# Performance work log

Hardware: AMD Instinct MI355X
Metric: run time of the kernel (lower is better)

## Reference

```python
import jax, jax.numpy as jnp
from jax import lax
import numpy as np

D_MODEL = 1024
BATCH = 16
SEQ = 256
DEPTH = 1
DEC_BATCH = 4
DEC_SEQ = 2048

GRID_W = 64
RET_HEADS = 4
RET_DK = 128
RET_DV = 256
RET_CHUNK = 128
HG_HEADS = 8
HG_DK = 128
HG_DV = 128
HG_CHUNK = 32
D_FF = 2816
N_MOD = 9
ROPE_BASE = 10000.0
EPS = 1e-6
RET_QK = RET_HEADS * RET_DK
RET_V = RET_HEADS * RET_DV
HG_KW = HG_HEADS * HG_DK
HG_VW = HG_HEADS * HG_DV
SPLITS = (RET_QK, RET_QK, RET_V, RET_V, HG_KW, HG_KW, HG_KW, HG_VW, HG_VW, D_MODEL, D_MODEL)
IN_WIDTH = sum(SPLITS)


def rms_norm(x, w):
    xf = x.astype(jnp.float32)
    y = xf * lax.rsqrt(jnp.mean(xf * xf, axis=-1, keepdims=True) + EPS)
    return (y * w.astype(jnp.float32)).astype(x.dtype)


def head_rms(x):
    return x * lax.rsqrt(jnp.mean(x * x, axis=-1, keepdims=True) + EPS)


def modulate(x, shift, scale):
    return x * (1.0 + scale) + shift


def swiglu(h, w13, w2):
    a, b = jnp.split(h @ w13, 2, axis=-1)
    return (jax.nn.silu(a) * b) @ w2


def rope_2d(x, n_tokens):
    rows = n_tokens // GRID_W
    r, cl = jnp.meshgrid(jnp.arange(rows), jnp.arange(GRID_W), indexing='ij')
    r = r.reshape(-1).astype(jnp.float32)
    cl = cl.reshape(-1).astype(jnp.float32)
    half = x.shape[-1] // 2
    quarter = half // 2
    inv_freq = ROPE_BASE ** (-jnp.arange(quarter, dtype=jnp.float32) / quarter)

    def rot(xh, pos):
        ang = pos[:, None] * inv_freq[None, :]
        cos = jnp.cos(ang)[None, :, None, :]
        sin = jnp.sin(ang)[None, :, None, :]
        x1, x2 = jnp.split(xh, 2, axis=-1)
        return jnp.concatenate([x1 * cos - x2 * sin, x2 * cos + x1 * sin], axis=-1)

    return jnp.concatenate([rot(x[..., :half], r), rot(x[..., half:], cl)], axis=-1)


def to_chunks(x, chunk):
    b, n = x.shape[:2]
    return x.reshape(b, n // chunk, chunk, *x.shape[2:]).swapaxes(0, 1)


def from_chunks(y):
    n, b, chunk = y.shape[:3]
    return y.swapaxes(0, 1).reshape(b, n * chunk, *y.shape[3:])


def retention_scan(q, k, v, log_g, s0):
    C = RET_CHUNK
    idx = jnp.arange(C, dtype=jnp.float32)
    diff = idx[:, None] - idx[None, :]
    causal = diff >= 0
    dmat = jnp.where(causal[None], jnp.exp(jnp.where(causal, diff, 0.0)[None] * log_g[:, None, None]), 0.0)
    q_dec = jnp.exp((idx + 1.0)[:, None] * log_g[None, :])
    k_dec = jnp.exp((C - 1.0 - idx)[:, None] * log_g[None, :])
    c_dec = jnp.exp(C * log_g)

    def step(s, inp):
        qc, kc, vc = inp
        scores = jnp.einsum('bihd,bjhd->bhij', qc, kc) * dmat[None]
        o = (jnp.einsum('bhij,bjhe->bihe', scores, vc)
             + jnp.einsum('bihd,bhde->bihe', qc * q_dec[None, :, :, None], s))
        s = c_dec[None, :, None, None] * s + jnp.einsum('bjhd,bjhe->bhde', kc * k_dec[None, :, :, None], vc)
        return s, o

    s_fin, o = lax.scan(step, s0, (to_chunks(q, C), to_chunks(k, C), to_chunks(v, C)))
    return from_chunks(o), s_fin


def gla_scan(q, k, v, log_f, s0):
    C = HG_CHUNK
    tri = jnp.tril(jnp.ones((C, C), dtype=bool))[None, :, :, None, None]

    def step(s, inp):
        qc, kc, vc, gc = inp
        b = jnp.cumsum(gc, axis=1)
        diff = b[:, :, None] - b[:, None, :]
        dec = jnp.where(tri, jnp.exp(jnp.where(tri, diff, 0.0)), 0.0)
        a = jnp.einsum('bthk,bshk,btshk->bhts', qc, kc, dec)
        o = jnp.einsum('bhts,bshv->bthv', a, vc) + jnp.einsum('bthk,bhkv->bthv', qc * jnp.exp(b), s)
        b_last = b[:, -1]
        s = (jnp.exp(b_last)[..., None] * s
             + jnp.einsum('bshk,bshv->bhkv', kc * jnp.exp(b_last[:, None] - b), vc))
        return s, o

    s_fin, o = lax.scan(step, s0, (to_chunks(q, C), to_chunks(k, C), to_chunks(v, C), to_chunks(log_f, C)))
    return from_chunks(o), s_fin


def flip(t):
    return jnp.flip(t, axis=1)


def mixer(h, s0_ret, s0_hg, use_rope, lp):
    f32 = jnp.float32
    B, L, _ = h.shape
    proj = h @ lp['w_in']
    cuts = np.cumsum(SPLITS)[:-1].tolist()
    rq, rk, rv, rg, hq, hff, hfb, hi, hog, gr, gh = jnp.split(proj, cuts, axis=-1)

    rq = rq.reshape(B, L, RET_HEADS, RET_DK).astype(f32)
    rk = rk.reshape(B, L, RET_HEADS, RET_DK).astype(f32)
    rv = rv.reshape(B, L, RET_HEADS, RET_DV).astype(f32)
    if use_rope:
        rq = rope_2d(rq, L)
        rk = rope_2d(rk, L)
    rk = rk * (RET_DK ** -0.5)
    log_gam = jax.nn.log_sigmoid(lp['ret_decay'].astype(f32))
    of, sf = retention_scan(rq, rk, rv, log_gam[0], s0_ret[:, 0])
    ob, sb = retention_scan(flip(rq), flip(rk), flip(rv), log_gam[1], s0_ret[:, 1])
    o_ret = head_rms(of + flip(ob)).reshape(B, L, RET_V) * jax.nn.silu(rg.astype(f32))
    y_ret = o_ret.astype(h.dtype) @ lp['w_ret_proj']

    q = jax.nn.silu(hq.reshape(B, L, HG_HEADS, HG_DK).astype(f32)) * (HG_DK ** -0.5)
    iv = hi.reshape(B, L, HG_HEADS, HG_DV).astype(f32)
    lb = lp['lb'].reshape(2, HG_HEADS, HG_DK)
    f_f = lb[0] + (1.0 - lb[0]) * jax.nn.sigmoid(hff.reshape(B, L, HG_HEADS, HG_DK).astype(f32))
    f_b = lb[1] + (1.0 - lb[1]) * jax.nn.sigmoid(hfb.reshape(B, L, HG_HEADS, HG_DK).astype(f32))
    of2, sf2 = gla_scan(q, 1.0 - f_f, iv, jnp.log(f_f), s0_hg[:, 0])
    ob2, sb2 = gla_scan(flip(q), flip(1.0 - f_b), flip(iv), flip(jnp.log(f_b)), s0_hg[:, 1])
    o_hg = head_rms(of2 + flip(ob2)) * lp['hg_norm_w'].astype(f32).reshape(HG_HEADS, HG_DV)
    o_hg = o_hg.reshape(B, L, HG_VW) * jax.nn.silu(hog.astype(f32))
    y_hg = o_hg.astype(h.dtype) @ lp['w_hg_proj']

    merged = jax.nn.sigmoid(gr) * y_ret + jax.nn.sigmoid(gh) * y_hg
    out = merged @ lp['w_o']
    return out, jnp.stack([sf, sb], axis=1), jnp.stack([sf2, sb2], axis=1)


def trunk_layer(x, mod, s0_ret, s0_hg, use_rope, lp):
    sh1, sc1, g1, sh2, sc2, g2, sh3, sc3, g3 = jnp.split(mod, N_MOD, axis=-1)
    nw = lp['norm_w']
    x = x + 0.5 * g1 * swiglu(modulate(rms_norm(x, nw[0]), sh1, sc1), lp['ffn1_w13'], lp['ffn1_w2'])
    mix, s_ret, s_hg = mixer(modulate(rms_norm(x, nw[1]), sh2, sc2), s0_ret, s0_hg, use_rope, lp)
    x = x + g2 * mix
    x = x + 0.5 * g3 * swiglu(modulate(rms_norm(x, nw[2]), sh3, sc3), lp['ffn2_w13'], lp['ffn2_w2'])
    return x, s_ret, s_hg


def setup_inputs(seed: int = 0) -> dict:
    key = jax.random.key(seed)
    ks = jax.random.split(key, 24)
    f32 = jnp.float32

    def nrm(k, shape, scale):
        return jax.random.normal(k, shape, f32) * scale

    ret_base = jnp.asarray(np.log(2.0 ** (5.0 + np.arange(RET_HEADS)) - 1.0), f32)
    return {
        'x_prompt': nrm(ks[0], (BATCH, SEQ, D_MODEL), 1.0),
        'x_sample': nrm(ks[1], (DEC_BATCH, DEC_SEQ, D_MODEL), 1.0),
        'state_ret': nrm(ks[2], (DEC_BATCH, DEPTH, 2, RET_HEADS, RET_DK, RET_DV), 0.5),
        'state_hgrn': nrm(ks[3], (DEC_BATCH, DEPTH, 2, HG_HEADS, HG_DK, HG_DV), 0.5),
        'c': nrm(ks[4], (DEC_BATCH, D_MODEL), 1.0),
        'c_ctx': nrm(ks[5], (D_MODEL,), 1.0),
        'ada_w': nrm(ks[6], (DEPTH, D_MODEL, N_MOD * D_MODEL), 0.5 * D_MODEL ** -0.5),
        'ada_b': nrm(ks[7], (DEPTH, N_MOD * D_MODEL), 0.01),
        'norm_w': 1.0 + nrm(ks[8], (DEPTH, 3, D_MODEL), 0.01),
        'ffn1_w13': nrm(ks[9], (DEPTH, D_MODEL, 2 * D_FF), D_MODEL ** -0.5),
        'ffn1_w2': nrm(ks[10], (DEPTH, D_FF, D_MODEL), D_FF ** -0.5),
        'ffn2_w13': nrm(ks[11], (DEPTH, D_MODEL, 2 * D_FF), D_MODEL ** -0.5),
        'ffn2_w2': nrm(ks[12], (DEPTH, D_FF, D_MODEL), D_FF ** -0.5),
        'w_in': nrm(ks[13], (DEPTH, D_MODEL, IN_WIDTH), D_MODEL ** -0.5),
        'ret_decay': ret_base[None, None, :] + nrm(ks[14], (DEPTH, 2, RET_HEADS), 0.1),
        'hg_lb_logits': nrm(ks[15], (2, DEPTH + 1, HG_KW), 0.1),
        'hg_norm_w': 1.0 + nrm(ks[16], (DEPTH, HG_VW), 0.01),
        'w_ret_proj': nrm(ks[17], (DEPTH, RET_V, D_MODEL), RET_V ** -0.5),
        'w_hg_proj': nrm(ks[18], (DEPTH, HG_VW, D_MODEL), HG_VW ** -0.5),
        'w_o': nrm(ks[19], (DEPTH, D_MODEL, D_MODEL), D_MODEL ** -0.5),
        'final_norm_w': 1.0 + nrm(ks[20], (D_MODEL,), 0.01),
    }


def reference(x_prompt, x_sample, state_ret, state_hgrn, c, c_ctx, ada_w, ada_b, norm_w,
              ffn1_w13, ffn1_w2, ffn2_w13, ffn2_w2, w_in, ret_decay, hg_lb_logits, hg_norm_w,
              w_ret_proj, w_hg_proj, w_o, final_norm_w):
    f32 = jnp.float32
    lb_all = jnp.cumsum(jax.nn.softmax(hg_lb_logits.astype(f32), axis=1), axis=1)
    bp = x_prompt.shape[0]
    zero_ret = jnp.zeros((bp, 2, RET_HEADS, RET_DK, RET_DV), f32)
    zero_hg = jnp.zeros((bp, 2, HG_HEADS, HG_DK, HG_DV), f32)
    xp, xs = x_prompt, x_sample
    new_ret, new_hg = [], []
    for l in range(DEPTH):
        lp = {
            'norm_w': norm_w[l], 'ffn1_w13': ffn1_w13[l], 'ffn1_w2': ffn1_w2[l],
            'ffn2_w13': ffn2_w13[l], 'ffn2_w2': ffn2_w2[l], 'w_in': w_in[l],
            'ret_decay': ret_decay[l], 'lb': lb_all[:, l], 'hg_norm_w': hg_norm_w[l],
            'w_ret_proj': w_ret_proj[l], 'w_hg_proj': w_hg_proj[l], 'w_o': w_o[l],
        }
        mod_ctx = (jax.nn.silu(c_ctx) @ ada_w[l] + ada_b[l])[None, None, :]
        mod_lat = (jax.nn.silu(c) @ ada_w[l] + ada_b[l])[:, None, :]
        xp, s_ret, s_hg = trunk_layer(xp, mod_ctx, zero_ret, zero_hg, False, lp)
        new_ret.append(s_ret)
        new_hg.append(s_hg)
        xs, _, _ = trunk_layer(xs, mod_lat, state_ret[:, l].astype(f32), state_hgrn[:, l].astype(f32), True, lp)
    y_prompt = rms_norm(xp, final_norm_w)
    y_sample = rms_norm(xs, final_norm_w)
    new_state_ret = jnp.stack(new_ret, axis=1).astype(x_prompt.dtype)
    new_state_hgrn = jnp.stack(new_hg, axis=1).astype(x_prompt.dtype)
    return (y_prompt, y_sample, new_state_ret, new_state_hgrn)
```

## Files before the change

kernel.hip:

```cpp
#include <hip/hip_runtime.h>
#include <hip/hip_cooperative_groups.h>
#include <cstdint>
#include <cstdio>
namespace cg = cooperative_groups;

#define DEVI __device__ __forceinline__
#define LAS __attribute__((address_space(3)))
#define GAS __attribute__((address_space(1)))

constexpr int D = 1024, MP = 4096, MS = 8192, MT = 12288, FF = 2816, NPROJ = 8192, NMOD = 9 * 1024;
constexpr int PASS_ROWS = 4096;
constexpr float EPS = 1e-6f;
constexpr int C_RQ = 0, C_RK = 512, C_RV = 1024, C_RG = 2048, C_HQ = 3072, C_GF = 4096, C_GB = 5120, C_HI = 6144, C_HOG = 7168;
constexpr int W_GR = 8192, WIN_N = 10240;
constexpr float QK_SCALE = 0.08838834764831845f;

constexpr size_t MiB = 1u << 20;
constexpr size_t WS_MOD = 0;
constexpr size_t WS_LB = 192 * 1024;
constexpr size_t WS_ROPE = 200 * 1024;
constexpr size_t WS_W13A = 1 * MiB, WS_W2A = 12 * MiB, WS_W13B = 18 * MiB, WS_W2B = 29 * MiB;
constexpr size_t WS_WIN = 35 * MiB, WS_WG = 51 * MiB, WS_WR = 55 * MiB, WS_WH = 57 * MiB, WS_WO = 59 * MiB;
constexpr size_t WS_H = 61 * MiB;
constexpr size_t WS_ORET = 85 * MiB, WS_OHG = 109 * MiB;
constexpr size_t WS_PROJ = 133 * MiB;
constexpr size_t WS_ST = 199 * MiB;

typedef unsigned short bf16_t;
typedef float f32x4 __attribute__((ext_vector_type(4)));
typedef float f32x2 __attribute__((ext_vector_type(2)));
typedef unsigned u32x4 __attribute__((ext_vector_type(4)));
typedef unsigned u32x2 __attribute__((ext_vector_type(2)));
typedef short bf16x8 __attribute__((ext_vector_type(8)));

// ... 39 lines not shown
        int wgid = (int)L; { const int q = nwg / NXCD, r = nwg % NXCD, xcd = wgid % NXCD, off = wgid / NXCD; wgid = (xcd < r ? xcd * (q + 1) : r * (q + 1) + (xcd - r) * q) + off; }
        const int nig = WGM * nN, gid = wgid / nig, fm = gid * WGM, gsz = (nM - fm) < WGM ? (nM - fm) : WGM;
        u.pm = fm + ((wgid % nig) % gsz); u.pn = (wgid % nig) / gsz; return true;
    }
    __device__ __forceinline__ void a_ready(const Unit&) const {}
    __device__ __forceinline__ void done(const Unit&) const {}
};


struct EpiSwiglu {
    static constexpr bool PERM = true, AFTER_DRAIN = false, HAS_MID = false;
    bf16_t* act;
    __device__ __forceinline__ void mid(f32x4 (&)[2][2][4][2], const Unit&, int, int, int, int) const {}
    __device__ __forceinline__ void operator()(const f32x4 (&acc)[2][2][4][2], const Unit& u, int wr, int wc, int fr, int fq) const {
        const int row0 = u.pm * BM + wr * 64 + fr, col0 = u.pn * 128 + wc * 32 + 8 * fq;
#pragma unroll
        for (int ai = 0; ai < 2; ++ai)
#pragma unroll
            for (int m = 0; m < 4; ++m) {
                float v[8];
#pragma unroll
                for (int n = 0; n < 2; ++n)
#pragma unroll
                    for (int e = 0; e < 4; ++e) { const float a = acc[ai][0][m][n][e], b = acc[ai][1][m][n][e]; v[n * 4 + e] = a / (1.0f + __expf(-a)) * b; }
                u32x4 w; w.x = ::pk2(v[0], v[1]); w.y = ::pk2(v[2], v[3]); w.z = ::pk2(v[4], v[5]); w.w = ::pk2(v[6], v[7]);
                *(u32x4*)(act + (size_t)(row0 + ai * HALF + m * 16) * 2816 + col0) = w;
            }
    }
};
struct EpiResid {
    static constexpr bool PERM = false, AFTER_DRAIN = false, HAS_MID = false;
    const float* xp; const float* xs; float* out; const float* mod; int gidx; float scale;
    __device__ __forceinline__ void mid(f32x4 (&)[2][2][4][2], const Unit&, int, int, int, int) const {}
    __device__ __forceinline__ void operator()(const f32x4 (&acc)[2][2][4][2], const Unit& u, int wr, int wc, int fr, int fq) const {
        const int rowt = u.pm * BM, row0 = rowt + wr * 64 + fr, col0 = u.pn * BM + wc * 32 + 4 * fq;
        const float* gate = mod + (size_t)(rowt < 4096 ? 0 : 1 + ((rowt - 4096) >> 11)) * 9216 + gidx * 1024;
        const float* xb = rowt < 4096 ? xp : xs - (size_t)4096 * 1024;
#pragma unroll
        for (int bj = 0; bj < 2; ++bj)
#pragma unroll
            for (int n = 0; n < 2; ++n) {
                const int c = col0 + bj * HALF + n * 16;
                const f32x4 g4 = *(const f32x4*)(gate + c) * scale;
#pragma unroll
                for (int ai = 0; ai < 2; ++ai)
#pragma unroll
                    for (int m = 0; m < 4; ++m) { const size_t off = (size_t)(row0 + ai * HALF + m * 16) * 1024 + c;
// ... 7 lines not shown
    __device__ __forceinline__ void mid(f32x4 (&)[2][2][4][2], const Unit&, int, int, int, int) const {}
    __device__ __forceinline__ void operator()(const f32x4 (&acc)[2][2][4][2], const Unit& u, int wr, int wc, int fr, int fq) const {
        const int row0 = u.pm * BM + wr * 64 + fr;
        if (u.pn < 4) {
            const int hh = wc >> 1, part = wc & 1, i0 = 8 * fq;
            const float sc = u.pn >= 2 ? 0.08838834764831845f : 1.0f;
#pragma unroll
            for (int ai = 0; ai < 2; ++ai)
#pragma unroll
                for (int m = 0; m < 4; ++m) {
                    const int row = row0 + ai * HALF + m * 16;
                    float cs[8], sn[8];
                    if (pass > 0) { const int t = row & 2047; const int pos = part ? (t & 63) : (t >> 6);
                        const f32x4* rp = (const f32x4*)(rope + (size_t)(pos * 32 + i0) * 2);
#pragma unroll
                        for (int q = 0; q < 4; ++q) { const f32x4 r4 = rp[q]; cs[2 * q] = r4[0]; sn[2 * q] = r4[1]; cs[2 * q + 1] = r4[2]; sn[2 * q + 1] = r4[3]; } }
                    else {
#pragma unroll
                        for (int q = 0; q < 8; ++q) { cs[q] = 1.0f; sn[q] = 0.0f; } }
                    float y1[8], y2[8];
#pragma unroll
                    for (int e = 0; e < 8; ++e) { const float x1 = acc[ai][0][m][e >> 2][e & 3], x2 = acc[ai][1][m][e >> 2][e & 3];
                        y1[e] = (x1 * cs[e] - x2 * sn[e]) * sc; y2[e] = (x2 * cs[e] + x1 * sn[e]) * sc; }
                    bf16_t* dst = PR + (size_t)row * 8192 + u.pn * BM + 128 * hh + 64 * part + i0;
                    u32x4 w; w.x = ::pk2(y1[0], y1[1]); w.y = ::pk2(y1[2], y1[3]); w.z = ::pk2(y1[4], y1[5]); w.w = ::pk2(y1[6], y1[7]);
                    *(u32x4*)dst = w;
                    w.x = ::pk2(y2[0], y2[1]); w.y = ::pk2(y2[2], y2[3]); w.z = ::pk2(y2[4], y2[5]); w.w = ::pk2(y2[6], y2[7]);
                    *(u32x4*)(dst + 32) = w;
                }
        } else {
            const int seg = u.pn >> 2;
#pragma unroll
            for (int bj = 0; bj < 2; ++bj) {
                const int col = u.pn * BM + bj * HALF + wc * 32 + 8 * fq;
                float l[8];
                if (seg == 4 || seg == 5) {
                    const f32x4 l0 = *(const f32x4*)(lb + (col - 4096)), l1 = *(const f32x4*)(lb + (col - 4096) + 4);
#pragma unroll
                    for (int e = 0; e < 4; ++e) { l[e] = l0[e]; l[4 + e] = l1[e]; }
                } else {
#pragma unroll
                    for (int e = 0; e < 8; ++e) l[e] = 0.f;
                }
#pragma unroll
                for (int ai = 0; ai < 2; ++ai)
#pragma unroll
                    for (int m = 0; m < 4; ++m) {
                        float v[8];
#pragma unroll
                        for (int e = 0; e < 8; ++e) { float x = acc[ai][bj][m][e >> 2][e & 3];
                            if (seg == 2 || seg == 7) x = x / (1.0f + __expf(-x));
                            else if (seg == 3) x = x / (1.0f + __expf(-x)) * 0.08838834764831845f;
                            else if (seg == 4 || seg == 5) x = __logf(l[e] + (1.0f - l[e]) / (1.0f + __expf(-x)));
                            v[e] = x; }
                        u32x4 w; w.x = ::pk2(v[0], v[1]); w.y = ::pk2(v[2], v[3]); w.z = ::pk2(v[4], v[5]); w.w = ::pk2(v[6], v[7]);
                        *(u32x4*)(PR + (size_t)(row0 + ai * HALF + m * 16) * 8192 + col) = w;
                    }
            }
        }
    }
};
struct EpiGates {
    static constexpr bool PERM = true, AFTER_DRAIN = false, HAS_MID = false;
    bf16_t* G;
    __device__ __forceinline__ void mid(f32x4 (&)[2][2][4][2], const Unit&, int, int, int, int) const {}
    __device__ __forceinline__ void operator()(const f32x4 (&acc)[2][2][4][2], const Unit& u, int wr, int wc, int fr, int fq) const {
        const int row0 = u.pm * BM + wr * 64 + fr;
#pragma unroll
        for (int bj = 0; bj < 2; ++bj) {
            const int col = u.pn * BM + bj * HALF + wc * 32 + 8 * fq;
#pragma unroll
            for (int ai = 0; ai < 2; ++ai)
#pragma unroll
                for (int m = 0; m < 4; ++m) {
                    float v[8];
#pragma unroll
                    for (int e = 0; e < 8; ++e) v[e] = 1.0f / (1.0f + __expf(-acc[ai][bj][m][e >> 2][e & 3]));
                    u32x4 w; w.x = ::pk2(v[0], v[1]); w.y = ::pk2(v[2], v[3]); w.z = ::pk2(v[4], v[5]); w.w = ::pk2(v[6], v[7]);
                    *(u32x4*)(G + (size_t)(row0 + ai * HALF + m * 16) * 2048 + col) = w;
                }
        }
    }
};
struct EpiMergeA {
    static constexpr bool PERM = false, AFTER_DRAIN = false, HAS_MID = false;
    const bf16_t* G; float* T;
    __device__ __forceinline__ void mid(f32x4 (&)[2][2][4][2], const Unit&, int, int, int, int) const {}
    __device__ __forceinline__ void operator()(const f32x4 (&acc)[2][2][4][2], const Unit& u, int wr, int wc, int fr, int fq) const {
        const int row0 = u.pm * BM + wr * 64 + fr, col0 = u.pn * BM + wc * 32 + 4 * fq;
#pragma unroll
        for (int ai = 0; ai < 2; ++ai)
#pragma unroll
            for (int m = 0; m < 4; ++m) { const size_t row = (size_t)(row0 + ai * HALF + m * 16);
#pragma unroll
                for (int bj = 0; bj < 2; ++bj)
#pragma unroll
                    for (int n = 0; n < 2; ++n) { const int c = col0 + bj * HALF + n * 16;
                        const u32x2 g = *(const u32x2*)(G + row * 2048 + c);
                        f32x4 v = acc[ai][bj][m][n]; v[0] *= ::bflo(g.x); v[1] *= ::bfhi(g.x); v[2] *= ::bflo(g.y); v[3] *= ::bfhi(g.y);
                        *(f32x4*)(T + row * 1024 + c) = v; } }
// ... 175 lines not shown
template <int T, int NCOL> struct TrBuf { u32x4 v0[(T >> 5) * (NCOL >> 5) / 8], v1[(T >> 5) * (NCOL >> 5) / 8]; };
template <int T, int NCOL> DEVI void tr_load(TrBuf<T, NCOL>& b, const bf16_t* src, size_t gstride, int tid) {
    const int lane = tid & 63, wv = tid >> 6; constexpr int nbj = T >> 5;
#pragma unroll
    for (int k = 0; k < (T >> 5) * (NCOL >> 5) / 8; ++k) { const int blk = wv + 8 * k, bj = blk % nbj, bc = blk / nbj, jp = bj * 16 + (lane & 15), cc = bc * 4 + (lane >> 4);
        b.v0[k] = *(const u32x4*)(src + (size_t)(2 * jp) * gstride + cc * 8); b.v1[k] = *(const u32x4*)(src + (size_t)(2 * jp + 1) * gstride + cc * 8); }
}
template <int T, int NCOL, class F> DEVI void tr_store(const TrBuf<T, NCOL>& b, ldsp dst, int ls, int tid, F scale) {
    const int lane = tid & 63, wv = tid >> 6; constexpr int nbj = T >> 5;
#pragma unroll
    for (int k = 0; k < (T >> 5) * (NCOL >> 5) / 8; ++k) { const int blk = wv + 8 * k, bj = blk % nbj, bc = blk / nbj, jp = bj * 16 + (lane & 15), cc = bc * 4 + (lane >> 4);
        const float s0 = scale(2 * jp), s1 = scale(2 * jp + 1);
#pragma unroll
        for (int q = 0; q < 4; ++q) {
            *(LAS unsigned*)(dst + (cc * 8 + 2 * q) * ls + jp * 4) = pk2(bflo(b.v0[k][q]) * s0, bflo(b.v1[k][q]) * s1);
            *(LAS unsigned*)(dst + (cc * 8 + 2 * q + 1) * ls + jp * 4) = pk2(bfhi(b.v0[k][q]) * s0, bfhi(b.v1[k][q]) * s1);
        } }
}
DEVI float log2_gamma(const P& p, int dir, int h) { const float rd = p.in[14][dir * 4 + h]; return -log2f(1.0f + expf(-rd)); }
DEVI u32x2 pack4(const f32x16& a, int g) { u32x2 w; w.x = pk2(a[4 * g], a[4 * g + 1]); w.y = pk2(a[4 * g + 2], a[4 * g + 3]); return w; }

DEVI void ret_stage_a(const P& p, ldsp lds, int pass, int item, int tid) {
    const int cg = item >> 2, h = item & 3, lane = tid & 63, w = __builtin_amdgcn_readfirstlane(tid >> 6), r = lane & 31, hh = lane >> 5;
    const bf16_t* PR = (const bf16_t*)(p.ws + WS_PROJ) + (size_t)(cg * 128) * NPROJ;
    const float lgf = log2_gamma(p, 0, h), lgb = log2_gamma(p, 1, h);
    ldsp vT = lds, kfT = lds + 69632, kbT = lds + 104448;
    { TrBuf<128, 256> bv; TrBuf<128, 128> bk;
      tr_load(bv, PR + C_RV + h * 256, NPROJ, tid); tr_load(bk, PR + C_RK + h * 128, NPROJ, tid);
      tr_store(bv, vT, 272, tid, [](int) { return 1.0f; });
      tr_store(bk, kfT, 272, tid, [lgf](int j) { return exp2f(lgf * (float)(127 - j)); });
      tr_store(bk, kbT, 272, tid, [lgb](int j) { return exp2f(lgb * (float)j); }); }
    __syncthreads();
#pragma unroll 1
    for (int dir = 0; dir < 2; ++dir) {
        f32x16 acc[4]; zero_acc(acc);
        mma_nx1<4>(acc, dir ? kbT : kfT, 272, 0, vT, 272, 32 * w, 8, r, hh);
        bf16_t* ST = (bf16_t*)(p.ws + WS_RST) + ((size_t)(cg * 4 + h) * 2 + dir) * 32768 + (size_t)(32 * w + r) * 128;
#pragma unroll
        for (int t = 0; t < 4; ++t)
#pragma unroll
            for (int g = 0; g < 4; ++g) *(u32x2*)(ST + 32 * t + 8 * g + 4 * hh) = pack4(acc[t], g);
    }
    __syncthreads();
}
template <int NB> DEVI void ret_b_item(const P& p, int pass, int idx, int nc) {
    const int dkg = idx & 15, e = (idx >> 4) & 255, hd = (idx >> 12) & 7, s = idx >> 15, dir = hd & 1, h = hd >> 1, dk0 = dkg * 8;
    const float cdec = exp2f(log2_gamma(p, dir, h) * 128.0f);
    float S[8];
    if (pass == 0) {
#pragma unroll
        for (int i = 0; i < 8; ++i) S[i] = 0.f;
// ... 48 lines not shown
            *(u32x4*)((bf16_t*)(p.ws + WS_HST) + cik * 16384 + e * 128 + dk0) = o;
#pragma unroll
            for (int qq = 0; qq < 4; ++qq) { const float da = qq < 2 ? d0[k][2 * qq] : d1[k][2 * qq - 4], db = qq < 2 ? d0[k][2 * qq + 1] : d1[k][2 * qq - 3];
                S[2 * qq] = da * S[2 * qq] + bflo(u[k][qq]); S[2 * qq + 1] = db * S[2 * qq + 1] + bfhi(u[k][qq]); }
        }
        ci += (long)NB * cs;
    }
    if (pass == 0) {
        float* ns = p.out + OUT_HG + ((size_t)(s * 2 + dir) * 8 + h) * 16384;
#pragma unroll
        for (int i = 0; i < 8; ++i) ns[(dk0 + i) * 128 + e] = S[i];
    }
}
DEVI void scan_stage_b(const P& p, int pass, int tid, int G) {
    const int nseq = pass == 0 ? 16 : 2, tot_r = nseq * 32768;
    for (int idx = blockIdx.x * 512 + tid; idx < 2 * tot_r; idx += G * 512) {
        if (idx < tot_r) { if (pass == 0) ret_b_item<2>(p, pass, idx, 2); else ret_b_item<8>(p, pass, idx, 16); }
        else { if (pass == 0) hg_b_item<4>(p, pass, idx - tot_r, 4); else hg_b_item<4>(p, pass, idx - tot_r, 32); }
    }
}
DEVI void ret_stage_c(const P& p, ldsp lds, int pass, int item, int tid) {
    const int cg = item >> 2, h = item & 3, lane = tid & 63, w = __builtin_amdgcn_readfirstlane(tid >> 6), r = lane & 31, hh = lane >> 5;
    const int nc = pass == 0 ? 2 : 16, c = cg % nc;
    const bf16_t* PR = (const bf16_t*)(p.ws + WS_PROJ) + (size_t)(cg * 128) * NPROJ;
    const float lgf = log2_gamma(p, 0, h), lgb = log2_gamma(p, 1, h);
    ldsp qL = lds, kP = lds + 34816, vS = lds + 69632; LAS float* red = (LAS float*)(lds + 139264);
    { NatBuf<128, 4> bq, bk; TrBuf<128, 256> bv;
      nat_load(bq, PR + C_RQ + h * 128, NPROJ, tid); nat_load(bk, PR + C_RK + h * 128, NPROJ, tid); tr_load(bv, PR + C_RV + h * 256, NPROJ, tid);
      nat_store(bq, qL, 272, tid); nat_store(bk, kP, 272, tid); tr_store(bv, vS, 272, tid, [](int) { return 1.0f; }); }
    __syncthreads();
    const int ib = w & 3, wh = w >> 2, i = 32 * ib + r;
    {
        f32x16 ap[2]; zero_acc(ap);
        mma_nx1<2>(ap, kP, 272, 64 * wh, qL, 272, 32 * ib, 8, r, hh);
        __syncthreads();
#pragma unroll
        for (int t = 0; t < 2; ++t)
#pragma unroll
            for (int g = 0; g < 4; ++g) {
                float v[4];
#pragma unroll
                for (int e2 = 0; e2 < 4; ++e2) { const int j = 64 * wh + 32 * t + 8 * g + 4 * hh + e2, d = i - j;
                    const float wgt = d > 0 ? exp2f(lgf * (float)d) : (d < 0 ? exp2f(lgb * (float)(-d)) : 2.0f);
                    v[e2] = ap[t][4 * g + e2] * wgt; }
                u32x2 o; o.x = pk2(v[0], v[1]); o.y = pk2(v[2], v[3]);
                *(LAS u32x2*)(kP + i * 272 + (64 * wh + 32 * t + 8 * g + 4 * hh) * 2) = o;
            }
        __syncthreads();
    }
    const bool has0 = pass != 0 || c != 0, has1 = pass != 0 || c != nc - 1;
    const bf16_t* ST0 = (const bf16_t*)(p.ws + WS_RST) + ((size_t)(cg * 4 + h) * 2) * 32768;
// ... 14 lines not shown
    }
    if (has0 && has1) {
        __syncthreads();
        nat_load(bs, ST0 + 32768, 128, tid);
        nat_store(bs, vS, 272, tid);
        __syncthreads();
        f32x16 tmp[4]; zero_acc(tmp);
        mma_nx1<4>(tmp, vS, 272, 128 * wh, qL, 272, 32 * ib, 8, r, hh);
        const float sc = exp2f(lgb * (float)(128 - i));
#pragma unroll
        for (int t = 0; t < 4; ++t)
#pragma unroll
            for (int q = 0; q < 16; ++q) acc[t][q] += tmp[t][q] * sc;
    }
    float ss = 0.f;
#pragma unroll
    for (int t = 0; t < 4; ++t)
#pragma unroll
        for (int q = 0; q < 16; ++q) ss += acc[t][q] * acc[t][q];
    ss += __shfl_xor(ss, 32);
    if (hh == 0) red[wh * 128 + i] = ss;
    __syncthreads();
    const float rstd = rsqrtf((red[i] + red[128 + i]) * (1.0f / 256.0f) + EPS);
    const bf16_t* rg = PR + (size_t)i * NPROJ + C_RG + h * 256 + 128 * wh;
    bf16_t* O = (bf16_t*)(p.ws + WS_ORET) + (size_t)(pass * PASS_ROWS + cg * 128 + i) * 1024 + h * 256 + 128 * wh;
#pragma unroll
    for (int t = 0; t < 4; ++t)
#pragma unroll
        for (int g = 0; g < 4; ++g) { const int e = 32 * t + 8 * g + 4 * hh; const u32x2 gv = *(const u32x2*)(rg + e);
            u32x2 o; o.x = pk2(acc[t][4 * g] * rstd * bflo(gv.x), acc[t][4 * g + 1] * rstd * bfhi(gv.x)); o.y = pk2(acc[t][4 * g + 2] * rstd * bflo(gv.y), acc[t][4 * g + 3] * rstd * bfhi(gv.y));
            *(u32x2*)(O + e) = o; }
    __syncthreads();
}

DEVI void hg_stage_a(const P& p, ldsp lds, int pass, int item, int tid) {
    const int cg = item >> 3, h = item & 7, lane = tid & 63, w = __builtin_amdgcn_readfirstlane(tid >> 6), r = lane & 31, hh = lane >> 5;
    const bf16_t* PR = (const bf16_t*)(p.ws + WS_PROJ) + (size_t)(cg * 64) * NPROJ;
    ldsp graw = lds, vT = lds + 34816, kT = lds + 53248;
    { NatBuf<64, 4> bf, bb; TrBuf<64, 128> bv;
      nat_load(bf, PR + C_GF + h * 128, NPROJ, tid); nat_load(bb, PR + C_GB + h * 128, NPROJ, tid); tr_load(bv, PR + C_HI + h * 128, NPROJ, tid);
      nat_store(bf, graw, 272, tid); nat_store(bb, graw + 17408, 272, tid); tr_store(bv, vT, 144, tid, [](int) { return 1.0f; }); }
    __syncthreads();
    if (tid < 256) {
        const int dir = tid >> 7, dk = tid & 127;
        const LAS bf16_t* g = (const LAS bf16_t*)(graw + dir * 17408) + dk;
        ldsp kd = kT + dir * 18432 + dk * 144;
        float run = 0.f;
        if (dir == 0) {
#pragma unroll 1
            for (int jg = 7; jg >= 0; --jg) {
                float v[8];
#pragma unroll
                for (int jj = 7; jj >= 0; --jj) { const float gv = bf2f(g[(8 * jg + jj) * 136]); v[jj] = (1.0f - __expf(gv)) * __expf(run); run += gv; }
                u32x4 o; o.x = pk2(v[0], v[1]); o.y = pk2(v[2], v[3]); o.z = pk2(v[4], v[5]); o.w = pk2(v[6], v[7]);
                *(LAS u32x4*)(kd + jg * 16) = o;
            }
        } else {
#pragma unroll 1
            for (int jg = 0; jg < 8; ++jg) {
                float v[8];
#pragma unroll
                for (int jj = 0; jj < 8; ++jj) { const float gv = bf2f(g[(8 * jg + jj) * 136]); v[jj] = (1.0f - __expf(gv)) * __expf(run); run += gv; }
                u32x4 o; o.x = pk2(v[0], v[1]); o.y = pk2(v[2], v[3]); o.z = pk2(v[4], v[5]); o.w = pk2(v[6], v[7]);
                *(LAS u32x4*)(kd + jg * 16) = o;
            }
        }
        ((float*)(p.ws + WS_HD))[((size_t)(cg * 8 + h) * 2 + dir) * 128 + dk] = __expf(run);
    }
    __syncthreads();
#pragma unroll 1
    for (int dir = 0; dir < 2; ++dir) {
        f32x16 acc[2]; zero_acc(acc);
        mma_nx1<2>(acc, kT + dir * 18432, 144, 64 * (w >> 2), vT, 144, 32 * (w & 3), 4, r, hh);
        bf16_t* ST = (bf16_t*)(p.ws + WS_HST) + ((size_t)(cg * 8 + h) * 2 + dir) * 16384 + (size_t)(32 * (w & 3) + r) * 128 + 64 * (w >> 2);
#pragma unroll
        for (int t = 0; t < 2; ++t)
#pragma unroll
            for (int g = 0; g < 4; ++g) *(u32x2*)(ST + 32 * t + 8 * g + 4 * hh) = pack4(acc[t], g);
    }
    __syncthreads();
}
DEVI void hg_stage_c(const P& p, ldsp lds, int pass, int item, int tid) {
    const int cg = item >> 3, h = item & 7, lane = tid & 63, w = __builtin_amdgcn_readfirstlane(tid >> 6), r = lane & 31, hh = lane >> 5;
    const int nc = pass == 0 ? 4 : 32, c = cg % nc;
    const bool hasF = pass != 0 || c != 0, hasB = pass != 0 || c != nc - 1;
    const bf16_t* PR = (const bf16_t*)(p.ws + WS_PROJ) + (size_t)(cg * 64) * NPROJ;
    ldsp raw = lds, img = lds + 69632, vT = lds + 139264; LAS float* ref = (LAS float*)(lds + 157696); LAS float* red = (LAS float*)(lds + 158720);
    { NatBuf<64, 4> bf, bb, bq; TrBuf<64, 128> bv;
      nat_load(bf, PR + C_GF + h * 128, NPROJ, tid); nat_load(bb, PR + C_GB + h * 128, NPROJ, tid); nat_load(bq, PR + C_HQ + h * 128, NPROJ, tid); tr_load(bv, PR + C_HI + h * 128, NPROJ, tid);
      nat_store(bf, raw, 272, tid); nat_store(bb, raw + 17408, 272, tid); nat_store(bq, raw + 34816, 272, tid); tr_store(bv, vT, 144, tid, [](int) { return 1.0f; }); }
    __syncthreads();
    if (tid < 256) {
        const int dir = tid >> 7, dk = tid & 127;
        const LAS bf16_t* g = (const LAS bf16_t*)(raw + dir * 17408) + dk;
        const LAS bf16_t* qr = (const LAS bf16_t*)(raw + 34816) + dk;
        LAS bf16_t* qi = (LAS bf16_t*)(img + dir * 34816) + dk; LAS bf16_t* ki = (LAS bf16_t*)(img + dir * 34816 + 17408) + dk;
        float d = 0.f;
#pragma unroll 4
        for (int t = 0; t < 32; ++t) { const int j = dir == 0 ? 31 - t : 32 + t; const float gv = bf2f(g[j * 136]);
            const float qv = bf2f(qr[j * 136]), kv = 1.0f - __expf(gv);
            qi[j * 136] = (bf16_t)f2bf(qv * __expf(d)); ki[j * 136] = (bf16_t)f2bf(kv * __expf(-d)); d -= gv; }
        ref[dir * 128 + dk] = __expf(-d);
        d = 0.f;
#pragma unroll 4
        for (int t = 0; t < 32; ++t) { const int j = dir == 0 ? 32 + t : 31 - t; const float gv = bf2f(g[j * 136]);
            d += gv;
            const float qv = bf2f(qr[j * 136]), kv = 1.0f - __expf(gv);
            qi[j * 136] = (bf16_t)f2bf(qv * __expf(d)); ki[j * 136] = (bf16_t)f2bf(kv * __expf(-d)); }
    }
    __syncthreads();
    ldsp qF = img, kF = img + 17408, qB = img + 34816, kB = img + 52224, Pm = kF;
    f32x16 af[1], ab[1];
// ... 19 lines not shown
    __syncthreads();
    if (w < 4) {
        const int i = 32 * (w & 1) + r;
#pragma unroll
        for (int g = 0; g < 4; ++g) { float v[4];
#pragma unroll
            for (int e2 = 0; e2 < 4; ++e2) { const int j = 32 * (w >> 1) + 8 * g + 4 * hh + e2; v[e2] = (j <= i ? af[0][4 * g + e2] : 0.f) + (j >= i ? ab[0][4 * g + e2] : 0.f); }
            u32x2 o; o.x = pk2(v[0], v[1]); o.y = pk2(v[2], v[3]);
            *(LAS u32x2*)(Pm + i * 144 + (32 * (w >> 1) + 8 * g + 4 * hh) * 2) = o; }
    }
    __syncthreads();
    const int eb = w >> 1, ib = w & 1, i = 32 * ib + r;
    f32x16 acc[1]; zero_acc(acc);
    mma_nx1<1>(acc, vT, 144, 32 * eb, Pm, 144, 32 * ib, 4, r, hh);
    if (hasF) mma_nx1<1>(acc, raw, 272, 32 * eb, qF, 272, 32 * ib, 8, r, hh);
    if (hasB) mma_nx1<1>(acc, raw + 34816, 272, 32 * eb, qB, 272, 32 * ib, 8, r, hh);
    float ss = 0.f;
#pragma unroll
    for (int q = 0; q < 16; ++q) ss += acc[0][q] * acc[0][q];
    ss += __shfl_xor(ss, 32);
    if (hh == 0) red[eb * 64 + i] = ss;
    __syncthreads();
    const float rstd = rsqrtf((red[i] + red[64 + i] + red[128 + i] + red[192 + i]) * (1.0f / 128.0f) + EPS);
    const bf16_t* og = PR + (size_t)i * NPROJ + C_HOG + h * 128 + 32 * eb;
    const float* nw = p.in[16] + h * 128 + 32 * eb;
    bf16_t* O = (bf16_t*)(p.ws + WS_OHG) + (size_t)(pass * PASS_ROWS + cg * 64 + i) * 1024 + h * 128 + 32 * eb;
#pragma unroll
    for (int g = 0; g < 4; ++g) { const int e = 8 * g + 4 * hh; const u32x2 gv = *(const u32x2*)(og + e); const f32x4 n4 = *(const f32x4*)(nw + e);
        u32x2 o; o.x = pk2(acc[0][4 * g] * rstd * n4[0] * bflo(gv.x), acc[0][4 * g + 1] * rstd * n4[1] * bfhi(gv.x));
        o.y = pk2(acc[0][4 * g + 2] * rstd * n4[2] * bflo(gv.y), acc[0][4 * g + 3] * rstd * n4[3] * bfhi(gv.y));
        *(u32x2*)(O + e) = o; }
    __syncthreads();
}
DEVI int scan_nitems(int b, int G) { return G == 256 ? (b < 128 ? 2 : 3) : (640 - b + G - 1) / G; }
DEVI int scan_item(int b, int G, int k) { return G == 256 ? (b < 128 ? (k == 0 ? b : 128 + b) : 256 + (b - 128) * 3 + k) : b + k * G; }
#undef SCAN_A
#undef SCAN_B
#undef SCAN_C
#define SCAN_A { int tid = threadIdx.x; asm volatile("" : "+v"(tid)); const int n_ = scan_nitems(blockIdx.x, G); \
    for (int k_ = 0; k_ < n_; ++k_) { const int it_ = scan_item(blockIdx.x, G, k_); int t2_ = tid; asm volatile("" : "+v"(t2_)); if (it_ < 128) ret_stage_a(p, lds, pass, it_, t2_); else hg_stage_a(p, lds, pass, it_ - 128, t2_); } }
#define SCAN_B { int tid = threadIdx.x; asm volatile("" : "+v"(tid)); scan_stage_b(p, pass, tid, G); }
#define SCAN_C { int tid = threadIdx.x; asm volatile("" : "+v"(tid)); const int n_ = scan_nitems(blockIdx.x, G); \
    for (int k_ = 0; k_ < n_; ++k_) { const int it_ = scan_item(blockIdx.x, G, k_); int t2_ = tid; asm volatile("" : "+v"(t2_)); if (it_ < 128) ret_stage_c(p, lds, pass, it_, t2_); else hg_stage_c(p, lds, pass, it_ - 128, t2_); } }

constexpr int NWAVES = 8;
constexpr int LDS_BYTES = 163840;

// ... 58 lines not shown
            for (int w = 0; w < 8; ++w) s += red[(w * 5 + r) * 64 + l];
            const int cc = blockIdx.x * 64 + l;
            ((float*)(p.ws + WS_MOD))[r * NMOD + cc] = s + p.in[7][cc]; }
        __syncthreads();
    }
    if ((int)blockIdx.x == G - 1) {
        for (int i = tid; i < 2048; i += 512) {
            const int d = i >> 10, k = i & 1023;
            const float l0 = p.in[15][(d * 2 + 0) * 1024 + k], l1 = p.in[15][(d * 2 + 1) * 1024 + k];
            ((float*)(p.ws + WS_LB))[i] = 1.0f / (1.0f + expf(l1 - l0));
            const int pos = i >> 5, fi = i & 31;
            const double inv = exp(-(double)fi / 32.0 * log(10000.0));
            const float angf = (float)pos * (float)inv;
            double a = (double)angf; const double twopi = 6.283185307179586476925;
            a -= twopi * rint(a / twopi);
            double s = 0.0, c = 0.0, a2 = a * a, tc = 1.0, ts = a;
            for (int n = 0; n < 14; ++n) { c += tc; s += ts; tc *= -a2 / ((2 * n + 1) * (2 * n + 2)); ts *= -a2 / ((2 * n + 2) * (2 * n + 3)); }
            float* rt = (float*)(p.ws + WS_ROPE); rt[i * 2] = (float)c; rt[i * 2 + 1] = (float)s;
        }
    }
    convert_items(p, lds, lane, wave, 0, CV_G0, blockIdx.x, G);
}

DEVI void phase_modnorm(const P& p, int which, int lane, int wave, int G) {
    const int gw = blockIdx.x * NWAVES + wave, NGW = G * NWAVES;
    for (int m = gw; m < MT; m += NGW) {
        const float* xr = which == 0 ? (m < MP ? p.in[0] + (size_t)m * D : p.in[1] + (size_t)(m - MP) * D) : p.out + (size_t)m * D;
        f32x4 v[4]; float ss = 0.f;
#pragma unroll
        for (int j = 0; j < 4; ++j) { v[j] = *(const f32x4*)(xr + 4 * lane + 256 * j); ss += (v[j][0] * v[j][0] + v[j][1] * v[j][1]) + (v[j][2] * v[j][2] + v[j][3] * v[j][3]); }
        const float rstd = rsqrtf(wave_sum(ss) * (1.0f / D) + EPS);
        if (which == 3) {
            float* o = p.out + (size_t)m * D;
#pragma unroll
            for (int j = 0; j < 4; ++j) { const int c = 4 * lane + 256 * j; const f32x4 w = *(const f32x4*)(p.in[20] + c); *(f32x4*)(o + c) = v[j] * rstd * w; }
        } else {
            const float* nw = p.in[8] + which * D;
            const float* mod = (const float*)(p.ws + WS_MOD) + (size_t)mod_row(m) * NMOD;
            const float* sh = mod + (which * 3) * D; const float* sc = mod + (which * 3 + 1) * D;
            bf16_t* h = (bf16_t*)(p.ws + WS_H) + (size_t)m * D;
#pragma unroll
            for (int j = 0; j < 4; ++j) { const int c = 4 * lane + 256 * j;
                const f32x4 w = *(const f32x4*)(nw + c), s4 = *(const f32x4*)(sc + c), h4 = *(const f32x4*)(sh + c);
                const f32x4 y = v[j] * rstd * w * (s4 + 1.0f) + h4;
                u32x2 o; o.x = pk2(y[0], y[1]); o.y = pk2(y[2], y[3]); *(u32x2*)(h + c) = o; }
        }
    }
}

typedef GAS unsigned gu32;
#define RLX_AGENT __ATOMIC_RELAXED, __HIP_MEMORY_SCOPE_AGENT
constexpr size_t WS_BAR = 256 * 1024;
#define XB_TMO      128
#define XB_XCNT(j)  (256  + 64 * (j))
#define XB_XSUB(j)  (1280 + 64 * (j))
#define XB_XGEN(j)  (2304 + 64 * (j))
#define XB_TOP      3328
#define XB_TOPGEN   3392
#define XCD_BAR_WORDS 3456
#define XB_SPIN_CAP (1u << 18)

__device__ __forceinline__ unsigned xb_ld(unsigned* p)              { return __hip_atomic_load(p, __ATOMIC_RELAXED, __HIP_MEMORY_SCOPE_AGENT); }
__device__ __forceinline__ unsigned xb_add(unsigned* p, unsigned v) { return __hip_atomic_fetch_add(p, v, __ATOMIC_RELAXED, __HIP_MEMORY_SCOPE_AGENT); }
__device__ __forceinline__ unsigned xb_xcc_id() { return (unsigned)__builtin_amdgcn_s_getreg((3 << 11) | 20) & 0xFu; }
#define XB_SPIN(cond, bar) do { unsigned _sp = 0; while (cond) { __builtin_amdgcn_s_sleep(1); \
    if ((++_sp & 255u) == 0u) { if (xb_ld(&(bar)[XB_TMO])) break; if (_sp > XB_SPIN_CAP) { atomicAdd(&(bar)[XB_TMO], 1u); break; } } } } while (0)

struct XcdBarrier {
    unsigned* bar; unsigned x;
    volatile LAS unsigned* st;
// ... 158 lines not shown
```

Baseline: 1.476 ms.

## Pad projection row stride, batch modnorm rows, specialize epilogues, use fast reciprocal

Pads the projection buffer row stride from 8192 to 8256 elements and updates every reader and writer, so strided tile loads no longer map to the same cache channels. The projection epilogue is split into per-segment template instantiations, which takes the segment branching out of the inner loop. Divisions in the sigmoid and SiLU epilogues become hardware reciprocals. The modnorm phase now loads six rows per wave before reducing, to raise memory-level parallelism, and hoists the norm-weight loads. The padding needs the workspace region to hold the extra columns, and the reciprocal trades a little precision.

```diff
diff --git a/kernel.hip b/kernel.hip
--- a/kernel.hip
+++ b/kernel.hip
@@ -10,6 +10,7 @@
 
 constexpr int D = 1024, MP = 4096, MS = 8192, MT = 12288, FF = 2816, NPROJ = 8192, NMOD = 9 * 1024;
 constexpr int PASS_ROWS = 4096;
+constexpr int PROJ_LD = 8192 + 64;
 constexpr float EPS = 1e-6f;
 constexpr int C_RQ = 0, C_RK = 512, C_RV = 1024, C_RG = 2048, C_HQ = 3072, C_GF = 4096, C_GB = 5120, C_HI = 6144, C_HOG = 7168;
 constexpr int W_GR = 8192, WIN_N = 10240;
@@ -95,7 +96,7 @@
 #pragma unroll
                 for (int n = 0; n < 2; ++n)
 #pragma unroll
-                    for (int e = 0; e < 4; ++e) { const float a = acc[ai][0][m][n][e], b = acc[ai][1][m][n][e]; v[n * 4 + e] = a / (1.0f + __expf(-a)) * b; }
+                    for (int e = 0; e < 4; ++e) { const float a = acc[ai][0][m][n][e], b = acc[ai][1][m][n][e]; v[n * 4 + e] = a * __builtin_amdgcn_rcpf(1.0f + __expf(-a)) * b; }
                 u32x4 w; w.x = ::pk2(v[0], v[1]); w.y = ::pk2(v[2], v[3]); w.z = ::pk2(v[4], v[5]); w.w = ::pk2(v[6], v[7]);
                 *(u32x4*)(act + (size_t)(row0 + ai * HALF + m * 16) * 2816 + col0) = w;
             }
@@ -149,7 +150,7 @@
 #pragma unroll
                     for (int e = 0; e < 8; ++e) { const float x1 = acc[ai][0][m][e >> 2][e & 3], x2 = acc[ai][1][m][e >> 2][e & 3];
                         y1[e] = (x1 * cs[e] - x2 * sn[e]) * sc; y2[e] = (x2 * cs[e] + x1 * sn[e]) * sc; }
-                    bf16_t* dst = PR + (size_t)row * 8192 + u.pn * BM + 128 * hh + 64 * part + i0;
+                    bf16_t* dst = PR + (size_t)row * PROJ_LD + u.pn * BM + 128 * hh + 64 * part + i0;
                     u32x4 w; w.x = ::pk2(y1[0], y1[1]); w.y = ::pk2(y1[2], y1[3]); w.z = ::pk2(y1[4], y1[5]); w.w = ::pk2(y1[6], y1[7]);
                     *(u32x4*)dst = w;
                     w.x = ::pk2(y2[0], y2[1]); w.y = ::pk2(y2[2], y2[3]); w.z = ::pk2(y2[4], y2[5]); w.w = ::pk2(y2[6], y2[7]);
@@ -157,33 +158,37 @@
                 }
         } else {
             const int seg = u.pn >> 2;
-#pragma unroll
-            for (int bj = 0; bj < 2; ++bj) {
-                const int col = u.pn * BM + bj * HALF + wc * 32 + 8 * fq;
-                float l[8];
-                if (seg == 4 || seg == 5) {
-                    const f32x4 l0 = *(const f32x4*)(lb + (col - 4096)), l1 = *(const f32x4*)(lb + (col - 4096) + 4);
-#pragma unroll
-                    for (int e = 0; e < 4; ++e) { l[e] = l0[e]; l[4 + e] = l1[e]; }
-                } else {
-#pragma unroll
-                    for (int e = 0; e < 8; ++e) l[e] = 0.f;
+            if (seg == 1 || seg == 6) plain<0>(acc, u, wr, wc, fr, fq);
+            else if (seg == 2 || seg == 7) plain<1>(acc, u, wr, wc, fr, fq);
+            else if (seg == 3) plain<2>(acc, u, wr, wc, fr, fq);
+            else plain<3>(acc, u, wr, wc, fr, fq);
+        }
+    }
+    template <int MODE> __device__ __forceinline__ void plain(const f32x4 (&acc)[2][2][4][2], const Unit& u, int wr, int wc, int fr, int fq) const {
+        const int row0 = u.pm * BM + wr * 64 + fr;
+#pragma unroll
+        for (int bj = 0; bj < 2; ++bj) {
+            const int col = u.pn * BM + bj * HALF + wc * 32 + 8 * fq;
+            float l[8];
+            if (MODE == 3) {
+                const f32x4 l0 = *(const f32x4*)(lb + (col - 4096)), l1 = *(const f32x4*)(lb + (col - 4096) + 4);
+#pragma unroll
+                for (int e = 0; e < 4; ++e) { l[e] = l0[e]; l[4 + e] = l1[e]; }
+            }
+#pragma unroll
+            for (int ai = 0; ai < 2; ++ai)
+#pragma unroll
+                for (int m = 0; m < 4; ++m) {
+                    float v[8];
+#pragma unroll
+                    for (int e = 0; e < 8; ++e) { float x = acc[ai][bj][m][e >> 2][e & 3];
+                        if (MODE == 1) x = x * __builtin_amdgcn_rcpf(1.0f + __expf(-x));
+                        else if (MODE == 2) x = x * 0.08838834764831845f * __builtin_amdgcn_rcpf(1.0f + __expf(-x));
+                        else if (MODE == 3) x = __logf(l[e] + (1.0f - l[e]) * __builtin_amdgcn_rcpf(1.0f + __expf(-x)));
+                        v[e] = x; }
+                    u32x4 w; w.x = ::pk2(v[0], v[1]); w.y = ::pk2(v[2], v[3]); w.z = ::pk2(v[4], v[5]); w.w = ::pk2(v[6], v[7]);
+                    *(u32x4*)(PR + (size_t)(row0 + ai * HALF + m * 16) * PROJ_LD + col) = w;
                 }
-#pragma unroll
-                for (int ai = 0; ai < 2; ++ai)
-#pragma unroll
-                    for (int m = 0; m < 4; ++m) {
-                        float v[8];
-#pragma unroll
-                        for (int e = 0; e < 8; ++e) { float x = acc[ai][bj][m][e >> 2][e & 3];
-                            if (seg == 2 || seg == 7) x = x / (1.0f + __expf(-x));
-                            else if (seg == 3) x = x / (1.0f + __expf(-x)) * 0.08838834764831845f;
-                            else if (seg == 4 || seg == 5) x = __logf(l[e] + (1.0f - l[e]) / (1.0f + __expf(-x)));
-                            v[e] = x; }
-                        u32x4 w; w.x = ::pk2(v[0], v[1]); w.y = ::pk2(v[2], v[3]); w.z = ::pk2(v[4], v[5]); w.w = ::pk2(v[6], v[7]);
-                        *(u32x4*)(PR + (size_t)(row0 + ai * HALF + m * 16) * 8192 + col) = w;
-                    }
-            }
         }
     }
 };
@@ -202,7 +207,7 @@
                 for (int m = 0; m < 4; ++m) {
                     float v[8];
 #pragma unroll
-                    for (int e = 0; e < 8; ++e) v[e] = 1.0f / (1.0f + __expf(-acc[ai][bj][m][e >> 2][e & 3]));
+                    for (int e = 0; e < 8; ++e) v[e] = __builtin_amdgcn_rcpf(1.0f + __expf(-acc[ai][bj][m][e >> 2][e & 3]));
                     u32x4 w; w.x = ::pk2(v[0], v[1]); w.y = ::pk2(v[2], v[3]); w.z = ::pk2(v[4], v[5]); w.w = ::pk2(v[6], v[7]);
                     *(u32x4*)(G + (size_t)(row0 + ai * HALF + m * 16) * 2048 + col) = w;
                 }
@@ -424,11 +429,11 @@
 
 DEVI void ret_stage_a(const P& p, ldsp lds, int pass, int item, int tid) {
     const int cg = item >> 2, h = item & 3, lane = tid & 63, w = __builtin_amdgcn_readfirstlane(tid >> 6), r = lane & 31, hh = lane >> 5;
-    const bf16_t* PR = (const bf16_t*)(p.ws + WS_PROJ) + (size_t)(cg * 128) * NPROJ;
+    const bf16_t* PR = (const bf16_t*)(p.ws + WS_PROJ) + (size_t)(cg * 128) * PROJ_LD;
     const float lgf = log2_gamma(p, 0, h), lgb = log2_gamma(p, 1, h);
     ldsp vT = lds, kfT = lds + 69632, kbT = lds + 104448;
     { TrBuf<128, 256> bv; TrBuf<128, 128> bk;
-      tr_load(bv, PR + C_RV + h * 256, NPROJ, tid); tr_load(bk, PR + C_RK + h * 128, NPROJ, tid);
+      tr_load(bv, PR + C_RV + h * 256, PROJ_LD, tid); tr_load(bk, PR + C_RK + h * 128, PROJ_LD, tid);
       tr_store(bv, vT, 272, tid, [](int) { return 1.0f; });
       tr_store(bk, kfT, 272, tid, [lgf](int j) { return exp2f(lgf * (float)(127 - j)); });
       tr_store(bk, kbT, 272, tid, [lgb](int j) { return exp2f(lgb * (float)j); }); }
@@ -523,11 +528,11 @@
 DEVI void ret_stage_c(const P& p, ldsp lds, int pass, int item, int tid) {
     const int cg = item >> 2, h = item & 3, lane = tid & 63, w = __builtin_amdgcn_readfirstlane(tid >> 6), r = lane & 31, hh = lane >> 5;
     const int nc = pass == 0 ? 2 : 16, c = cg % nc;
-    const bf16_t* PR = (const bf16_t*)(p.ws + WS_PROJ) + (size_t)(cg * 128) * NPROJ;
+    const bf16_t* PR = (const bf16_t*)(p.ws + WS_PROJ) + (size_t)(cg * 128) * PROJ_LD;
     const float lgf = log2_gamma(p, 0, h), lgb = log2_gamma(p, 1, h);
     ldsp qL = lds, kP = lds + 34816, vS = lds + 69632; LAS float* red = (LAS float*)(lds + 139264);
     { NatBuf<128, 4> bq, bk; TrBuf<128, 256> bv;
-      nat_load(bq, PR + C_RQ + h * 128, NPROJ, tid); nat_load(bk, PR + C_RK + h * 128, NPROJ, tid); tr_load(bv, PR + C_RV + h * 256, NPROJ, tid);
+      nat_load(bq, PR + C_RQ + h * 128, PROJ_LD, tid); nat_load(bk, PR + C_RK + h * 128, PROJ_LD, tid); tr_load(bv, PR + C_RV + h * 256, PROJ_LD, tid);
       nat_store(bq, qL, 272, tid); nat_store(bk, kP, 272, tid); tr_store(bv, vS, 272, tid, [](int) { return 1.0f; }); }
     __syncthreads();
     const int ib = w & 3, wh = w >> 2, i = 32 * ib + r;
@@ -588,7 +593,7 @@
     if (hh == 0) red[wh * 128 + i] = ss;
     __syncthreads();
     const float rstd = rsqrtf((red[i] + red[128 + i]) * (1.0f / 256.0f) + EPS);
-    const bf16_t* rg = PR + (size_t)i * NPROJ + C_RG + h * 256 + 128 * wh;
+    const bf16_t* rg = PR + (size_t)i * PROJ_LD + C_RG + h * 256 + 128 * wh;
     bf16_t* O = (bf16_t*)(p.ws + WS_ORET) + (size_t)(pass * PASS_ROWS + cg * 128 + i) * 1024 + h * 256 + 128 * wh;
 #pragma unroll
     for (int t = 0; t < 4; ++t)
@@ -601,10 +606,10 @@
 
 DEVI void hg_stage_a(const P& p, ldsp lds, int pass, int item, int tid) {
     const int cg = item >> 3, h = item & 7, lane = tid & 63, w = __builtin_amdgcn_readfirstlane(tid >> 6), r = lane & 31, hh = lane >> 5;
-    const bf16_t* PR = (const bf16_t*)(p.ws + WS_PROJ) + (size_t)(cg * 64) * NPROJ;
+    const bf16_t* PR = (const bf16_t*)(p.ws + WS_PROJ) + (size_t)(cg * 64) * PROJ_LD;
     ldsp graw = lds, vT = lds + 34816, kT = lds + 53248;
     { NatBuf<64, 4> bf, bb; TrBuf<64, 128> bv;
-      nat_load(bf, PR + C_GF + h * 128, NPROJ, tid); nat_load(bb, PR + C_GB + h * 128, NPROJ, tid); tr_load(bv, PR + C_HI + h * 128, NPROJ, tid);
+      nat_load(bf, PR + C_GF + h * 128, PROJ_LD, tid); nat_load(bb, PR + C_GB + h * 128, PROJ_LD, tid); tr_load(bv, PR + C_HI + h * 128, PROJ_LD, tid);
       nat_store(bf, graw, 272, tid); nat_store(bb, graw + 17408, 272, tid); tr_store(bv, vT, 144, tid, [](int) { return 1.0f; }); }
     __syncthreads();
     if (tid < 256) {
@@ -650,10 +655,10 @@
     const int cg = item >> 3, h = item & 7, lane = tid & 63, w = __builtin_amdgcn_readfirstlane(tid >> 6), r = lane & 31, hh = lane >> 5;
     const int nc = pass == 0 ? 4 : 32, c = cg % nc;
     const bool hasF = pass != 0 || c != 0, hasB = pass != 0 || c != nc - 1;
-    const bf16_t* PR = (const bf16_t*)(p.ws + WS_PROJ) + (size_t)(cg * 64) * NPROJ;
+    const bf16_t* PR = (const bf16_t*)(p.ws + WS_PROJ) + (size_t)(cg * 64) * PROJ_LD;
     ldsp raw = lds, img = lds + 69632, vT = lds + 139264; LAS float* ref = (LAS float*)(lds + 157696); LAS float* red = (LAS float*)(lds + 158720);
     { NatBuf<64, 4> bf, bb, bq; TrBuf<64, 128> bv;
-      nat_load(bf, PR + C_GF + h * 128, NPROJ, tid); nat_load(bb, PR + C_GB + h * 128, NPROJ, tid); nat_load(bq, PR + C_HQ + h * 128, NPROJ, tid); tr_load(bv, PR + C_HI + h * 128, NPROJ, tid);
+      nat_load(bf, PR + C_GF + h * 128, PROJ_LD, tid); nat_load(bb, PR + C_GB + h * 128, PROJ_LD, tid); nat_load(bq, PR + C_HQ + h * 128, PROJ_LD, tid); tr_load(bv, PR + C_HI + h * 128, PROJ_LD, tid);
       nat_store(bf, raw, 272, tid); nat_store(bb, raw + 17408, 272, tid); nat_store(bq, raw + 34816, 272, tid); tr_store(bv, vT, 144, tid, [](int) { return 1.0f; }); }
     __syncthreads();
     if (tid < 256) {
@@ -719,7 +724,7 @@
     if (hh == 0) red[eb * 64 + i] = ss;
     __syncthreads();
     const float rstd = rsqrtf((red[i] + red[64 + i] + red[128 + i] + red[192 + i]) * (1.0f / 128.0f) + EPS);
-    const bf16_t* og = PR + (size_t)i * NPROJ + C_HOG + h * 128 + 32 * eb;
+    const bf16_t* og = PR + (size_t)i * PROJ_LD + C_HOG + h * 128 + 32 * eb;
     const float* nw = p.in[16] + h * 128 + 32 * eb;
     bf16_t* O = (bf16_t*)(p.ws + WS_OHG) + (size_t)(pass * PASS_ROWS + cg * 64 + i) * 1024 + h * 128 + 32 * eb;
 #pragma unroll
@@ -824,30 +829,41 @@
     convert_items(p, lds, lane, wave, 0, CV_G0, blockIdx.x, G);
 }
 
-DEVI void phase_modnorm(const P& p, int which, int lane, int wave, int G) {
-    const int gw = blockIdx.x * NWAVES + wave, NGW = G * NWAVES;
-    for (int m = gw; m < MT; m += NGW) {
+template <int RB> DEVI void modnorm_rows(const P& p, int which, int lane, int m0, int mstep, int nrows) {
+    f32x4 v[RB][4];
+#pragma unroll
+    for (int k = 0; k < RB; ++k) { const int m = m0 + k * mstep; if (k < nrows) {
         const float* xr = which == 0 ? (m < MP ? p.in[0] + (size_t)m * D : p.in[1] + (size_t)(m - MP) * D) : p.out + (size_t)m * D;
-        f32x4 v[4]; float ss = 0.f;
-#pragma unroll
-        for (int j = 0; j < 4; ++j) { v[j] = *(const f32x4*)(xr + 4 * lane + 256 * j); ss += (v[j][0] * v[j][0] + v[j][1] * v[j][1]) + (v[j][2] * v[j][2] + v[j][3] * v[j][3]); }
+#pragma unroll
+        for (int j = 0; j < 4; ++j) v[k][j] = *(const f32x4*)(xr + 4 * lane + 256 * j); } }
+    f32x4 w[4];
+    const float* nw = which == 3 ? p.in[20] : p.in[8] + which * D;
+#pragma unroll
+    for (int j = 0; j < 4; ++j) w[j] = *(const f32x4*)(nw + 4 * lane + 256 * j);
+#pragma unroll
+    for (int k = 0; k < RB; ++k) { const int m = m0 + k * mstep; if (k < nrows) {
+        float ss = 0.f;
+#pragma unroll
+        for (int j = 0; j < 4; ++j) ss += (v[k][j][0] * v[k][j][0] + v[k][j][1] * v[k][j][1]) + (v[k][j][2] * v[k][j][2] + v[k][j][3] * v[k][j][3]);
         const float rstd = rsqrtf(wave_sum(ss) * (1.0f / D) + EPS);
         if (which == 3) {
             float* o = p.out + (size_t)m * D;
 #pragma unroll
-            for (int j = 0; j < 4; ++j) { const int c = 4 * lane + 256 * j; const f32x4 w = *(const f32x4*)(p.in[20] + c); *(f32x4*)(o + c) = v[j] * rstd * w; }
+            for (int j = 0; j < 4; ++j) *(f32x4*)(o + 4 * lane + 256 * j) = v[k][j] * rstd * w[j];
         } else {
-            const float* nw = p.in[8] + which * D;
             const float* mod = (const float*)(p.ws + WS_MOD) + (size_t)mod_row(m) * NMOD;
             const float* sh = mod + (which * 3) * D; const float* sc = mod + (which * 3 + 1) * D;
             bf16_t* h = (bf16_t*)(p.ws + WS_H) + (size_t)m * D;
 #pragma unroll
             for (int j = 0; j < 4; ++j) { const int c = 4 * lane + 256 * j;
-                const f32x4 w = *(const f32x4*)(nw + c), s4 = *(const f32x4*)(sc + c), h4 = *(const f32x4*)(sh + c);
-                const f32x4 y = v[j] * rstd * w * (s4 + 1.0f) + h4;
+                const f32x4 s4 = *(const f32x4*)(sc + c), h4 = *(const f32x4*)(sh + c);
+                const f32x4 y = v[k][j] * rstd * w[j] * (s4 + 1.0f) + h4;
                 u32x2 o; o.x = pk2(y[0], y[1]); o.y = pk2(y[2], y[3]); *(u32x2*)(h + c) = o; }
-        }
-    }
+        } } }
+}
+DEVI void phase_modnorm(const P& p, int which, int lane, int wave, int G) {
+    const int gw = blockIdx.x * NWAVES + wave, NGW = G * NWAVES;
+    for (int m = gw; m < MT; m += 6 * NGW) { const int left = (MT - m + NGW - 1) / NGW; modnorm_rows<6>(p, which, lane, m, NGW, left < 6 ? left : 6); }
 }
 
 typedef GAS unsigned gu32;
```

Result: faster. 1.376 ms (-6.8%).
